# Performance work log

Measured on AMD Instinct MI355X. Metric: run time of the kernel, lower is better.

## Reference

```python
import jax, jax.numpy as jnp
from jax import lax

D_MODEL = 1024
BATCH = 1
SEQ = 16384
DEPTH = 2

N_EVEN = (DEPTH + 1) // 2
N_ODD = DEPTH // 2

LRU_WIDTH = 512
LRU_BLOCKS = 8
LRU_BLOCK = LRU_WIDTH // LRU_BLOCKS
LRU_CONV = 4
LRU_C = 8.0

MLA_HEADS = 8
Q_LORA = 256
KV_LORA = 128
QK_NOPE = 64
QK_ROPE = 32
V_HEAD = 64
ROPE_THETA = 10000.0
Q_BLOCK = 128

EVEN_IN = 2 * LRU_WIDTH + Q_LORA + KV_LORA + QK_ROPE
EVEN_MIX = LRU_WIDTH + MLA_HEADS * V_HEAD

M_HEADS = 4
M_QK = 128
M_V = 256
M_CHUNK = 64
GATE_CAP = 15.0
ODD_IN = 2 * M_HEADS * M_QK + 2 * M_HEADS * M_V + 2 * M_HEADS
ODD_MIX = M_HEADS * M_V

D_FF = 2816
FFN_CONV = 3
EPS = 1e-6


def rms_norm(x, g):
    xf = x.astype(jnp.float32)
    y = xf * lax.rsqrt(jnp.mean(xf * xf, axis=-1, keepdims=True) + EPS)
    return (y * g.astype(jnp.float32)).astype(x.dtype)


def causal_dwconv(x, w, b):
    k = w.shape[0]
    s = x.shape[1]
    xp = jnp.pad(x, ((0, 0), (k - 1, 0), (0, 0)))
    y = b
    for j in range(k):
        y = y + xp[:, j:j + s] * w[j]
    return y


def rope_cos_sin(positions):
    half = QK_ROPE // 2
    inv_freq = ROPE_THETA ** (-jnp.arange(half, dtype=jnp.float32) / half)
    ang = positions.astype(jnp.float32)[..., None] * inv_freq
    return jnp.cos(ang), jnp.sin(ang)


def apply_rope(x, cos, sin):
    x1, x2 = jnp.split(x.astype(jnp.float32), 2, axis=-1)
    return jnp.concatenate([x1 * cos - x2 * sin, x2 * cos + x1 * sin], axis=-1).astype(x.dtype)


def rg_lru(xr, gate, conv_w, conv_b, w_a, b_a, w_x, b_x, lam):
    bsz, s, _ = xr.shape
    xc = causal_dwconv(xr, conv_w, conv_b).astype(jnp.float32)
    xb = xc.reshape(bsz, s, LRU_BLOCKS, LRU_BLOCK)
    r = jax.nn.sigmoid(jnp.einsum("bsgi,gij->bsgj", xb, w_a.astype(jnp.float32)) + b_a).reshape(bsz, s, LRU_WIDTH)
    i = jax.nn.sigmoid(jnp.einsum("bsgi,gij->bsgj", xb, w_x.astype(jnp.float32)) + b_x).reshape(bsz, s, LRU_WIDTH)
    log_a = -LRU_C * r * jax.nn.softplus(-lam.astype(jnp.float32))
    a = jnp.exp(log_a)
    u = jnp.sqrt(-jnp.expm1(2.0 * log_a)) * (i * xc)

    def combine(left, right):
        a1, b1 = left
        a2, b2 = right
        return a1 * a2, a2 * b1 + b2

    _, h = lax.associative_scan(combine, (a, u), axis=1)
    return (h * jax.nn.gelu(gate.astype(jnp.float32))).astype(xr.dtype)


def causal_attention(q, k, v):
    bsz, s, h, dq = q.shape
    nb = s // Q_BLOCK
    qb = jnp.moveaxis(q.reshape(bsz, nb, Q_BLOCK, h, dq), 1, 0)
    key_idx = jnp.arange(s)
    neg = jnp.finfo(jnp.float32).min

    def one_block(args):
        blk, qi = args
        sc = jnp.einsum("bqhd,bkhd->bhqk", qi, k).astype(jnp.float32)
        q_idx = blk * Q_BLOCK + jnp.arange(Q_BLOCK)
        sc = jnp.where(key_idx[None, :] <= q_idx[:, None], sc, neg)
        p = jax.nn.softmax(sc, axis=-1).astype(v.dtype)
        return jnp.einsum("bhqk,bkhd->bqhd", p, v)

    out = lax.map(one_block, (jnp.arange(nb), qb))
    return jnp.moveaxis(out, 0, 1).reshape(bsz, s, h, v.shape[-1])


def mla(q_lat, kv_lat, k_rope, positions, q_norm_g, w_qb, kv_norm_g, w_kvb):
    bsz, s, _ = q_lat.shape
    q = (rms_norm(q_lat, q_norm_g) @ w_qb).reshape(bsz, s, MLA_HEADS, QK_NOPE + QK_ROPE)
    kv = (rms_norm(kv_lat, kv_norm_g) @ w_kvb).reshape(bsz, s, MLA_HEADS, QK_NOPE + V_HEAD)
    k_nope, v = kv[..., :QK_NOPE], kv[..., QK_NOPE:]
    cos, sin = rope_cos_sin(positions)
    q_pe = apply_rope(q[..., QK_NOPE:], cos[:, :, None, :], sin[:, :, None, :])
    k_pe = apply_rope(k_rope, cos, sin)
    scale = (QK_NOPE + QK_ROPE) ** -0.5
    q_full = jnp.concatenate([q[..., :QK_NOPE], q_pe], axis=-1) * scale
    k_full = jnp.concatenate([k_nope, jnp.broadcast_to(k_pe[:, :, None, :], (bsz, s, MLA_HEADS, QK_ROPE))], axis=-1)
    out = causal_attention(q_full, k_full, v)
    return out.reshape(bsz, s, MLA_HEADS * V_HEAD)


def even_mixer(h, positions, w_in, lru_conv_w, lru_conv_b, lru_w_a, lru_b_a, lru_w_x, lru_b_x, lru_lambda,
               q_norm_g, w_qb, kv_norm_g, w_kvb, w_out):
    z = h @ w_in
    c1 = LRU_WIDTH
    c2 = 2 * LRU_WIDTH
    c3 = c2 + Q_LORA
    c4 = c3 + KV_LORA
    xr, gate, q_lat, kv_lat, k_rope = jnp.split(z, [c1, c2, c3, c4], axis=-1)
    y_lru = rg_lru(xr, gate, lru_conv_w, lru_conv_b, lru_w_a, lru_b_a, lru_w_x, lru_b_x, lru_lambda)
    y_mla = mla(q_lat, kv_lat, k_rope, positions, q_norm_g, w_qb, kv_norm_g, w_kvb)
    return jnp.concatenate([y_lru, y_mla.astype(y_lru.dtype)], axis=-1) @ w_out


def chunk_view(t, nc):
    bsz, s, h = t.shape[:3]
    t = t.reshape(bsz, nc, M_CHUNK, h, *t.shape[3:])
    return jnp.moveaxis(t, (1, 3), (0, 2))


def mlstm(q, k, v, i_pre, f_pre):
    bsz, s, h, dk = q.shape
    dv = v.shape[-1]
    nc = s // M_CHUNK
    q = q * dk ** -0.5
    log_f = jax.nn.log_sigmoid(f_pre)
    causal = jnp.tril(jnp.ones((M_CHUNK, M_CHUNK), dtype=bool))

    def step(carry, inp):
        c_st, n_st, m_st = carry
        qc, kc, vc, ic, fc = inp
        b = jnp.cumsum(fc, axis=-1)
        d = jnp.where(causal, b[..., :, None] - b[..., None, :] + ic[..., None, :], -jnp.inf)
        inter = b + m_st[..., None]
        m_t = jnp.maximum(inter, jnp.max(d, axis=-1))
        w = jnp.exp(d - m_t[..., None])
        g = jnp.exp(inter - m_t)
        sc = jnp.einsum("bhtd,bhsd->bhts", qc, kc) * w
        num = g[..., None] * jnp.einsum("bhtd,bhde->bhte", qc, c_st) + jnp.einsum("bhts,bhse->bhte", sc, vc)
        den = g * jnp.einsum("bhtd,bhd->bht", qc, n_st) + jnp.sum(sc, axis=-1)
        h_out = num / jnp.maximum(jnp.abs(den), jnp.exp(-m_t))[..., None]
        b_last = b[..., -1]
        w_end = b_last[..., None] - b + ic
        m_new = jnp.maximum(b_last + m_st, jnp.max(w_end, axis=-1))
        g_end = jnp.exp(b_last + m_st - m_new)
        w_s = jnp.exp(w_end - m_new[..., None])
        c_new = g_end[..., None, None] * c_st + jnp.einsum("bhs,bhsd,bhse->bhde", w_s, kc, vc)
        n_new = g_end[..., None] * n_st + jnp.einsum("bhs,bhsd->bhd", w_s, kc)
        return (c_new, n_new, m_new), h_out

    init = (jnp.zeros((bsz, h, dk, dv), jnp.float32), jnp.zeros((bsz, h, dk), jnp.float32),
            jnp.zeros((bsz, h), jnp.float32))
    xs = (chunk_view(q, nc), chunk_view(k, nc), chunk_view(v, nc), chunk_view(i_pre, nc), chunk_view(log_f, nc))
    _, hs = lax.scan(step, init, xs)
    return jnp.moveaxis(hs, (0, 2), (1, 3)).reshape(bsz, s, h, dv)


def soft_cap(t):
    return GATE_CAP * jnp.tanh(t / GATE_CAP)


def odd_mixer(h, w_in, b_igate, b_fgate, out_norm_g, w_out):
    bsz, s, _ = h.shape
    z = (h @ w_in).astype(jnp.float32)
    c1 = M_HEADS * M_QK
    c2 = 2 * c1
    c3 = c2 + M_HEADS * M_V
    c4 = c3 + M_HEADS * M_V
    c5 = c4 + M_HEADS
    q, k, v, o, ig, fg = jnp.split(z, [c1, c2, c3, c4, c5], axis=-1)
    ig = soft_cap(ig + b_igate.astype(jnp.float32))
    fg = soft_cap(fg + b_fgate.astype(jnp.float32))
    hh = mlstm(q.reshape(bsz, s, M_HEADS, M_QK), k.reshape(bsz, s, M_HEADS, M_QK),
               v.reshape(bsz, s, M_HEADS, M_V), ig, fg)
    hh = hh * lax.rsqrt(jnp.mean(hh * hh, axis=-1, keepdims=True) + EPS)
    y = hh.reshape(bsz, s, ODD_MIX) * out_norm_g.astype(jnp.float32) * jax.nn.sigmoid(o)
    return y.astype(h.dtype) @ w_out


def conv_ffn(h, w_up, conv_w, conv_b, w_down):
    u = causal_dwconv(h @ w_up, conv_w, conv_b)
    g, val = jnp.split(u, 2, axis=-1)
    return (jax.nn.silu(g) * val) @ w_down


def setup_inputs(seed: int = 0) -> dict:
    key = jax.random.key(seed)
    ks = iter(jax.random.split(key, 40))

    def w(shape, fan_in):
        return jax.random.normal(next(ks), shape, jnp.float32) * fan_in ** -0.5

    def gain(shape):
        return 1.0 + 0.05 * jax.random.normal(next(ks), shape, jnp.float32)

    def bias(shape, scale=0.02):
        return scale * jax.random.normal(next(ks), shape, jnp.float32)

    x = jax.random.normal(next(ks), (BATCH, SEQ, D_MODEL), jnp.float32)
    positions = jnp.broadcast_to(jnp.arange(SEQ, dtype=jnp.int32)[None, :], (BATCH, SEQ))
    a_init = jax.random.uniform(next(ks), (N_EVEN, LRU_WIDTH), jnp.float32, minval=0.9, maxval=0.999)
    lru_lambda = jnp.log(a_init) - jnp.log1p(-a_init)
    return {
        "x": x,
        "positions": positions,
        "e_norm_g": gain((N_EVEN, D_MODEL)),
        "e_w_in": w((N_EVEN, D_MODEL, EVEN_IN), D_MODEL),
        "e_lru_conv_w": w((N_EVEN, LRU_CONV, LRU_WIDTH), LRU_CONV),
        "e_lru_conv_b": bias((N_EVEN, LRU_WIDTH)),
        "e_lru_w_a": w((N_EVEN, LRU_BLOCKS, LRU_BLOCK, LRU_BLOCK), LRU_BLOCK),
        "e_lru_b_a": bias((N_EVEN, LRU_BLOCKS, LRU_BLOCK)),
        "e_lru_w_x": w((N_EVEN, LRU_BLOCKS, LRU_BLOCK, LRU_BLOCK), LRU_BLOCK),
        "e_lru_b_x": bias((N_EVEN, LRU_BLOCKS, LRU_BLOCK)),
        "e_lru_lambda": lru_lambda,
        "e_q_norm_g": gain((N_EVEN, Q_LORA)),
        "e_w_qb": w((N_EVEN, Q_LORA, MLA_HEADS * (QK_NOPE + QK_ROPE)), Q_LORA),
        "e_kv_norm_g": gain((N_EVEN, KV_LORA)),
        "e_w_kvb": w((N_EVEN, KV_LORA, MLA_HEADS * (QK_NOPE + V_HEAD)), KV_LORA),
        "e_w_out": w((N_EVEN, EVEN_MIX, D_MODEL), EVEN_MIX),
        "o_norm_g": gain((N_ODD, D_MODEL)),
# ... rest of the reference not shown
```

## Files before the change

kernel.hip:

```cpp
#include <hip/hip_runtime.h>
#include <hip/hip_cooperative_groups.h>
#include <cstdio>
#include <cstdint>
namespace cg = cooperative_groups;

typedef unsigned short bf16_t;
typedef short bf16x8 __attribute__((ext_vector_type(8)));
typedef short s16x4 __attribute__((ext_vector_type(4)));
typedef float f32x2 __attribute__((ext_vector_type(2)));
typedef float f32x4 __attribute__((ext_vector_type(4)));
typedef float f32x16 __attribute__((ext_vector_type(16)));
typedef unsigned u32x2 __attribute__((ext_vector_type(2)));
typedef unsigned u32x4 __attribute__((ext_vector_type(4)));
typedef __bf16 bf16x2_t __attribute__((ext_vector_type(2)));
#define LAS __attribute__((address_space(3)))
#define DI __device__ __forceinline__

constexpr int S = 16384;
constexpr float EPS = 1e-6f;
constexpr float LOG2E = 1.4426950408889634f;

constexpr size_t O_W1T = 0;
constexpr size_t O_WQT = O_W1T + (size_t)1536 * 1024 * 2;
constexpr size_t O_WKT = O_WQT + (size_t)768 * 256 * 2;
// ... 8 lines not shown
constexpr size_t O_WO2T = O_WOINT + (size_t)3072 * 1024 * 2;
constexpr size_t O_ROWSS = O_WO2T + (size_t)1024 * 1024 * 2;
constexpr size_t O_RSQ = O_ROWSS + (size_t)5 * S * 4;
constexpr size_t O_RSKV = O_RSQ + (size_t)S * 4;
constexpr size_t O_CSTAB = O_RSKV + (size_t)S * 4;
constexpr size_t O_CHA = O_CSTAB + (size_t)S * 32 * 4;
constexpr size_t O_CHH = O_CHA + (size_t)256 * 512 * 4;
constexpr size_t O_GB = O_CHH + (size_t)256 * 512 * 4;
constexpr size_t O_GE = O_GB + (size_t)4 * S * 4;
constexpr size_t O_GPM = O_GE + (size_t)4 * S * 4;
constexpr size_t O_BL = O_GPM + (size_t)4 * S * 4;
constexpr size_t O_ML = O_BL + 4096;
constexpr size_t O_MST = O_ML + 4096;
constexpr size_t O_NST = O_MST + 4096;
constexpr size_t O_BAR = O_NST + (size_t)256 * 4 * 128 * 4;
constexpr size_t BAR_BYTES = 16384;
constexpr size_t O_XB = O_BAR + BAR_BYTES;
constexpr size_t XB_ROWS = 16648;
constexpr size_t O_ARENA = O_XB + XB_ROWS * 2048;
constexpr size_t O_Z = O_ARENA;
constexpr size_t O_XC = O_Z + (size_t)S * 1536 * 2;
constexpr size_t O_QB = O_XC + (size_t)S * 512 * 2;
constexpr size_t O_KB = O_QB + (size_t)8 * S * 96 * 2;
constexpr size_t O_VT = O_KB + (size_t)8 * S * 96 * 2;
constexpr size_t O_MIX = O_VT + (size_t)512 * S * 2;
constexpr size_t O_END0 = O_MIX + (size_t)S * 1024 * 2;
constexpr size_t O_ACT = O_ARENA;
constexpr size_t O_RI = O_XB;
constexpr size_t O_CST = O_XB;
constexpr size_t O_QOK = O_CST + (size_t)256 * 4 * 256 * 128 * 2;
constexpr size_t O_KVT = O_QOK + (size_t)S * 2048 * 2;
constexpr size_t O_END1 = O_KVT + (size_t)1536 * S * 2;
constexpr size_t WS_NEED = (O_END0 > O_END1 ? O_END0 : O_END1);
static_assert(WS_NEED <= (size_t)268435456, "workspace");
static_assert(O_QOK >= O_ARENA, "QOK must not overlap XB");
static_assert(O_ACT + (size_t)(S + 240) * 2816 * 2 <= (size_t)268435456, "act");

constexpr int LDS_BYTES = 147456;

struct Args {
    const float* in[28];
    float* out;
    unsigned char* ws;
    int pad; int pad2;
};

struct ArgP { const __attribute__((address_space(4))) Args* p;
    DI const float* in(int i) const { return p->in[i]; } DI float* out() const { return p->out; } DI unsigned char* ws() const { return p->ws; } };
DI unsigned pk2(float lo, float hi) { f32x2 v = {lo, hi}; bf16x2_t b = __builtin_convertvector(v, bf16x2_t); return __builtin_bit_cast(unsigned, b); }
DI bf16_t f2bf(float f) { return (bf16_t)(pk2(f, 0.f) & 0xffffu); }
DI int ltid(int wv) { asm volatile("" : "+s"(wv)); int l = __builtin_amdgcn_mbcnt_hi(~0u, __builtin_amdgcn_mbcnt_lo(~0u, 0u)); return wv * 64 + l; }
DI int lbid() { int t = blockIdx.x; asm volatile("" : "+s"(t)); return t; }
DI float bf2f(bf16_t b) { return __uint_as_float(((unsigned)b) << 16); }
DI float bflo(unsigned u) { return __uint_as_float(u << 16); }
DI float bfhi(unsigned u) { return __uint_as_float(u & 0xffff0000u); }
DI float wave_sum(float v) {
#pragma unroll
    for (int o = 1; o < 64; o <<= 1) v += __shfl_xor(v, o);
    return v;
}
DI float fexp(float x) { return __builtin_amdgcn_exp2f(x * LOG2E); }
DI float sigmoidf_(float x) { return __builtin_amdgcn_rcpf(1.f + fexp(-x)); }
DI int crow(int r, int hi) { return (r & 3) + 8 * (r >> 2) + 4 * hi; }
DI float rs_from_ss(float ss) { return rsqrtf(ss * (1.f / 1024.f) + EPS); }

namespace pg8 {
constexpr int BM = 256, BK = 64, HALF = 128, HTB = HALF * BK * 2, STAGE_BYTES = 8 * HTB, NXCD = 8, WGM = 8;
DI int lds_byte(int r, int c) { const int st = (r >> 4) * 2 + (c >> 5), rr = r & 15, cc = c & 31, ob = rr * 64 + cc * 2; return st * 1024 + (ob ^ (((ob >> 9) & 1) << 5)); }
DI void stage_rc(int b, int& R, int& C) { const int st = b / 1024, sb = b % 1024, swz = sb ^ (((sb >> 9) & 1) << 5); R = (st >> 1) * 16 + swz / 64; C = (st & 1) * 32 + (swz % 64) / 2; }
DI int perm32(int rho) { const int n = rho >> 4, i = rho & 15; return 8 * (i >> 2) + 4 * n + (i & 3); }
struct Unit { int pm, pn; };
struct StaticOrder {
    int nM, nN, nwg, G, c;
    DI void init(int nM_, int nN_, int G_, int c_) { nM = nM_; nN = nN_; nwg = nM * nN; G = G_; c = c_; }
    DI bool next(int i, Unit& u) const {
        const long L = (long)i * G + c; if (L >= nwg) return false;
        int wgid = (int)L; { const int q = nwg / NXCD, r = nwg % NXCD, xcd = wgid % NXCD, off = wgid / NXCD; wgid = (xcd < r ? xcd * (q + 1) : r * (q + 1) + (xcd - r) * q) + off; }
        const int nig = WGM * nN, gid = wgid / nig, fm = gid * WGM, gsz = (nM - fm) < WGM ? (nM - fm) : WGM;
        u.pm = fm + ((wgid % nig) % gsz); u.pn = (wgid % nig) / gsz; return true;
    }
};

template <bool AMAP, class Epi>
DI void gemm_phase(int wv, LAS unsigned char* lds, const bf16_t* A, int lda, const bf16_t* Bt, int ldb, int K_, int nM, int nN, const Epi& E) {
    int K = K_; asm volatile("" : "+s"(K));
    const int tid = ltid(wv), wid = __builtin_amdgcn_readfirstlane(tid >> 6), lane = tid & 63, wr = wid >> 2, wc = wid & 3, fr = lane & 15, fq = lane >> 4;
    const int nt = K / BK;
    StaticOrder SO; SO.init(nM, nN, (int)gridDim.x, lbid());
    int voffA[2], voffB[2];
#pragma unroll
    for (int i = 0; i < 2; ++i) { int R, C; stage_rc(tid * 16 + i * 8192, R, C); const int Rb = (R & ~31) + perm32(R & 31);
        const int Ra = AMAP ? (62 * (R >> 6) + (R & 63) - 2) : R;
        voffA[i] = (Ra * lda + C) * 2; voffB[i] = (Rb * ldb + C) * 2; }
    const size_t kstep = (size_t)(BK * 2);
    const size_t hstepA = (size_t)(AMAP ? 124 : 128) * lda * 2, hstepB = (size_t)HALF * ldb * 2;
    const size_t tstepA = 2 * hstepA, tstepB = 2 * hstepB;
    const unsigned ldsw = (unsigned)wid * 1024u;
    const int aoff = lds_byte(wr * 64 + fr, fq * 8), boff = lds_byte(wc * 32 + fr, fq * 8);
#define PG8_SA(b, h) (((b) * 2 + (h)) * HTB)
#define PG8_SB(b, h) ((4 + (b) * 2 + (h)) * HTB)
#define PG8_STAGE(bufoff, gbase, voff) do { _Pragma("unroll") for (int _i = 0; _i < 2; ++_i) \
        __builtin_amdgcn_global_load_lds((const unsigned*)((const char*)(gbase) + (long)(voff)[_i]), (LAS unsigned*)(lds + (bufoff) + ldsw + _i * 8192), 16, 0, 0); } while (0)
#define PG8_LDA(dst, b, h) do { _Pragma("unroll") for (int m = 0; m < 4; ++m) _Pragma("unroll") for (int k = 0; k < 2; ++k) dst[m][k] = *(const LAS bf16x8*)(lds + PG8_SA(b, h) + aoff + m * 2048 + k * 1024); } while (0)
#define PG8_LDB(dst, b, h) do { _Pragma("unroll") for (int n = 0; n < 2; ++n) _Pragma("unroll") for (int k = 0; k < 2; ++k) dst[n][k] = *(const LAS bf16x8*)(lds + PG8_SB(b, h) + boff + n * 2048 + k * 1024); } while (0)
#define PG8_MMA(ai, bj, At, Bt_) do { __builtin_amdgcn_s_setprio(1); _Pragma("unroll") for (int m = 0; m < 4; ++m) _Pragma("unroll") for (int n = 0; n < 2; ++n) _Pragma("unroll") for (int k = 0; k < 2; ++k) \
        acc[ai][bj][m][n] = __builtin_amdgcn_mfma_f32_16x16x32_bf16(Bt_[n][k], At[m][k], acc[ai][bj][m][n], 0, 0, 0); __builtin_amdgcn_s_setprio(0); } while (0)
#define PG8_WAIT_V(n) asm volatile("s_waitcnt vmcnt(" #n ")" ::: "memory")
#define PG8_WAIT_L(n) asm volatile("s_waitcnt lgkmcnt(" #n ")" ::: "memory")
#define PG8_BAR __builtin_amdgcn_s_barrier()
#define PG8_SCHED __builtin_amdgcn_sched_barrier(0)
    Unit cur, nxt; int ui = 0;
    if (!SO.next(0, cur)) return;
    f32x4 acc[2][2][4][2];
#pragma unroll
    for (int a = 0; a < 2; ++a)
#pragma unroll
        for (int b = 0; b < 2; ++b)
#pragma unroll
            for (int m = 0; m < 4; ++m)
#pragma unroll
                for (int n = 0; n < 2; ++n) acc[a][b][m][n] = (f32x4){0.f, 0.f, 0.f, 0.f};
    bf16x8 At[4][2], B0[2][2], B1[2][2];
    const char* cA = (const char*)A + (size_t)cur.pm * tstepA; const char* cB = (const char*)Bt + (size_t)cur.pn * tstepB;
    PG8_STAGE(PG8_SB(0, 0), cB, voffB); PG8_STAGE(PG8_SA(0, 0), cA, voffA); PG8_STAGE(PG8_SB(0, 1), cB + hstepB, voffB); PG8_STAGE(PG8_SA(0, 1), cA + hstepA, voffA);
    if (wr == 1) PG8_BAR;
    PG8_WAIT_V(4); PG8_BAR;
    PG8_STAGE(PG8_SB(1, 0), cB + kstep, voffB); PG8_STAGE(PG8_SA(1, 0), cA + kstep, voffA); PG8_STAGE(PG8_SB(1, 1), cB + hstepB + kstep, voffB);
    PG8_WAIT_V(6); PG8_BAR;
    for (;;) {
        const bool has_next = SO.next(ui + 1, nxt);
        const char* nA = has_next ? (const char*)A + (size_t)nxt.pm * tstepA : cA; const char* nB = has_next ? (const char*)Bt + (size_t)nxt.pn * tstepB : cB;
        for (int t = 0; t < nt; t += 2) {
            const bool last = (t == nt - 2);
            const char* a1 = cA + (size_t)(t + 1) * kstep;
            const char* a2 = last ? nA : cA + (size_t)(t + 2) * kstep; const char* b2 = last ? nB : cB + (size_t)(t + 2) * kstep;
            const char* a3 = a2 + kstep; const char* b3 = b2 + kstep;
            PG8_LDB(B0, 0, 0); PG8_SCHED; PG8_LDA(At, 0, 0); PG8_STAGE(PG8_SA(1, 1), a1 + hstepA, voffA);
            PG8_WAIT_L(8); PG8_BAR; PG8_WAIT_L(0); PG8_MMA(0, 0, At, B0); PG8_BAR; PG8_SCHED;
            PG8_LDB(B1, 0, 1); PG8_STAGE(PG8_SB(0, 0), b2, voffB);
            PG8_BAR; PG8_WAIT_L(0); PG8_MMA(0, 1, At, B1); PG8_BAR;
            PG8_LDA(At, 0, 1); PG8_STAGE(PG8_SA(0, 0), a2, voffA);
            PG8_BAR; PG8_WAIT_L(0); PG8_MMA(1, 0, At, B0); PG8_BAR; PG8_SCHED;
            PG8_STAGE(PG8_SB(0, 1), b2 + hstepB, voffB);
            PG8_WAIT_V(6); PG8_BAR; PG8_MMA(1, 1, At, B1); PG8_BAR;
            PG8_LDB(B0, 1, 0); PG8_SCHED; PG8_LDA(At, 1, 0); PG8_STAGE(PG8_SA(0, 1), a2 + hstepA, voffA);
            PG8_WAIT_L(8); PG8_BAR; PG8_WAIT_L(0); PG8_MMA(0, 0, At, B0); PG8_BAR; PG8_SCHED;
            PG8_LDB(B1, 1, 1); PG8_STAGE(PG8_SB(1, 0), b3, voffB);
            PG8_BAR; PG8_WAIT_L(0); PG8_MMA(0, 1, At, B1); PG8_BAR;
            PG8_LDA(At, 1, 1); PG8_STAGE(PG8_SA(1, 0), a3, voffA);
            PG8_BAR; PG8_WAIT_L(0); PG8_MMA(1, 0, At, B0); PG8_BAR; PG8_SCHED;
            PG8_STAGE(PG8_SB(1, 1), b3 + hstepB, voffB);
            PG8_WAIT_V(6); PG8_BAR; PG8_MMA(1, 1, At, B1); PG8_BAR;
        }
        E(acc, cur, wr, wc, fr, fq);
        if (!has_next) break;
#pragma unroll
        for (int a = 0; a < 2; ++a)
#pragma unroll
            for (int b = 0; b < 2; ++b)
#pragma unroll
                for (int m = 0; m < 4; ++m)
#pragma unroll
                    for (int n = 0; n < 2; ++n) acc[a][b][m][n] = (f32x4){0.f, 0.f, 0.f, 0.f};
        cur = nxt; cA = nA; cB = nB; ++ui;
    }
    PG8_WAIT_V(0);
    if (wr == 0) PG8_BAR;
    PG8_BAR;
#undef PG8_SA
#undef PG8_SB
#undef PG8_STAGE
#undef PG8_LDA
#undef PG8_LDB
#undef PG8_MMA
#undef PG8_WAIT_V
#undef PG8_WAIT_L
#undef PG8_BAR
#undef PG8_SCHED
}
}
using pg8::Unit;
typedef f32x4 AccT[2][2][4][2];

template <int SMODE> struct EpiRowBf16 {
    bf16_t* O; int ldc; const float* sc;
    DI void operator()(const AccT& acc, const Unit& u, int wr, int wc, int fr, int fq) const {
        const int row0 = u.pm * 256 + wr * 64 + fr, col0 = u.pn * 256 + wc * 32 + 8 * fq;
#pragma unroll
        for (int ai = 0; ai < 2; ++ai)
#pragma unroll
            for (int m = 0; m < 4; ++m) { const int row = row0 + ai * 128 + m * 16;
                float s = 1.f; if (SMODE == 1) s = rs_from_ss(sc[row]); if (SMODE == 2) s = sc[row];
                bf16_t* rowp = O + (size_t)row * ldc + col0;
// ... 342 lines not shown
    } while (0)
#define AT_STEPM(C0, C1, MC, N0, N1, MN, t_) do { \
        AT_WRITEK((t_) + 1); AT_WRITEV(t_); \
        __syncthreads(); \
        AT_LOADK((t_) + 2); AT_LOADV((t_) + 1); \
        AT_SM1(C0, C1, MC, t_, 0); MN = mref; AT_QK(N0, N1, (t_) + 1); AT_SM2(C0, C1, t_); \
    } while (0)
#define AT_STEPB(C0, C1, MC, N0, N1, MN, t_) do { \
        if ((t_) + 1 < NT) AT_WRITEK((t_) + 1); AT_WRITEV(t_); \
        __syncthreads(); \
        if ((t_) + 2 < NT) AT_LOADK((t_) + 2); if ((t_) + 1 < NT) AT_LOADV((t_) + 1); \
        if ((t_) + 1 <= wlim) { MN = mref; AT_QK(N0, N1, (t_) + 1); } \
        if ((t_) <= wlim) { AT_SM1(C0, C1, MC, t_, 1); AT_SM2(C0, C1, t_); } \
    } while (0)
    f32x16 pA0, pA1, pB0 = {}, pB1 = {}; float mA = 0.f, mB = 0.f;
    AT_LOADK(0); AT_WRITEK(0);
    __syncthreads();
    AT_LOADK(1); AT_LOADV(0);
    AT_QK(pA0, pA1, 0);
    int t = 0;
    for (; t < 4 * qb; t += 2) {
        AT_STEPM(pA0, pA1, mA, pB0, pB1, mB, t);
        AT_STEPM(pB0, pB1, mB, pA0, pA1, mA, t + 1);
    }
    for (; t < NT; t += 2) {
        AT_STEPB(pA0, pA1, mA, pB0, pB1, mB, t);
        AT_STEPB(pB0, pB1, mB, pA0, pA1, mA, t + 1);
    }
#undef AT_STEPM
#undef AT_STEPB
#undef AT_LOADK
#undef AT_LOADV
#undef AT_WRITEK
#undef AT_WRITEV
#undef AT_QK
#undef AT_SM1
#undef AT_SM2
    lrun += __shfl_xor(lrun, 32);
    const float inv = 1.f / lrun;
    bf16_t* op = MIX + (size_t)qg * 1024 + 512 + h * 64;
#pragma unroll
    for (int g = 0; g < 4; ++g) { const int dv = 8 * g + 4 * hi;
        u32x2 w; w.x = pk2(o0[4 * g] * inv, o0[4 * g + 1] * inv); w.y = pk2(o0[4 * g + 2] * inv, o0[4 * g + 3] * inv); *(u32x2*)(op + dv) = w;
        u32x2 w2; w2.x = pk2(o1[4 * g] * inv, o1[4 * g + 1] * inv); w2.y = pk2(o1[4 * g + 2] * inv, o1[4 * g + 3] * inv); *(u32x2*)(op + 32 + dv) = w2; }
    __syncthreads();
}
DI void phase_attn(int wv, const ArgP a, LAS unsigned char* lds) {
    unsigned char* ws = a.ws();
    const bf16_t* QB = (const bf16_t*)(ws + O_QB); const bf16_t* KB = (const bf16_t*)(ws + O_KB); const bf16_t* VT = (const bf16_t*)(ws + O_VT); bf16_t* MIX = (bf16_t*)(ws + O_MIX);
    for (int b = blockIdx.x; b < 256; b += gridDim.x) {
        const int v = (b & 7) * 32 + (b >> 3), h = v >> 5, s = v & 31;
        attn_unit(wv, h, 63 - s, QB, KB, VT, MIX, lds);
        attn_unit(wv, h, s, QB, KB, VT, MIX, lds);
    }
}

DI void phase_m_gates(int wv, const ArgP a, LAS unsigned char* lds) {
    unsigned char* ws = a.ws(); const int tid = ltid(wv), wave = tid >> 6, lane = tid & 63;
    const float* HF = a.out(); const float* rowss = (const float*)(ws + O_ROWSS) + 2 * S;
    const float* Wg = a.in(17); const float* gn = a.in(16);
    LAS float* wgs = (LAS float*)lds;
    LAS float* pre = (LAS float*)(lds + 32768);
    float* GB = (float*)(ws + O_GB); float* GE = (float*)(ws + O_GE); float* GPM = (float*)(ws + O_GPM);
    float* BL = (float*)(ws + O_BL); float* ML = (float*)(ws + O_ML);
    for (int e = tid; e < 8192; e += 512) { const int k = e >> 3, j = e & 7; wgs[e] = Wg[(size_t)k * 3080 + 3072 + j] * gn[k]; }
    __syncthreads();
    for (int c = blockIdx.x; c < 256; c += gridDim.x) {
#pragma unroll 4
        for (int i = 0; i < 8; ++i) { const int t = c * 64 + wave * 8 + i;
            float acc[8];
#pragma unroll
            for (int j = 0; j < 8; ++j) acc[j] = 0.f;
#pragma unroll
            for (int jj = 0; jj < 4; ++jj) { const int k0 = jj * 256 + lane * 4; const f32x4 hv = *(const f32x4*)(HF + (size_t)t * 1024 + k0);
#pragma unroll
                for (int kk = 0; kk < 4; ++kk) { const f32x4 w0 = *(const LAS f32x4*)(wgs + (k0 + kk) * 8), w1 = *(const LAS f32x4*)(wgs + (k0 + kk) * 8 + 4);
                    acc[0] += hv[kk] * w0[0]; acc[1] += hv[kk] * w0[1]; acc[2] += hv[kk] * w0[2]; acc[3] += hv[kk] * w0[3];
                    acc[4] += hv[kk] * w1[0]; acc[5] += hv[kk] * w1[1]; acc[6] += hv[kk] * w1[2]; acc[7] += hv[kk] * w1[3]; } }
            const float rs = rs_from_ss(rowss[t]);
#pragma unroll
            for (int j = 0; j < 8; ++j) { const float v = wave_sum(acc[j]) * rs; if (lane == j) pre[(wave * 8 + i) * 8 + j] = v; }
        }
        __syncthreads();
        if (tid < 4) { const int h = tid; const float bi = a.in(18)[h], bfg = a.in(19)[h];
            float b = 0.f, pm = -1e30f;
            for (int i = 0; i < 64; ++i) {
                const float ig = 15.f * tanhf((pre[i * 8 + h] + bi) * (1.f / 15.f));
                const float fg = 15.f * tanhf((pre[i * 8 + 4 + h] + bfg) * (1.f / 15.f));
                const float lf = -log1pf(expf(-fg));
                b += lf; const float e = ig - b; pm = fmaxf(pm, e);
                const size_t o = (size_t)h * S + c * 64 + i; GB[o] = b; GE[o] = e; GPM[o] = pm; }
            BL[c * 4 + h] = b; ML[c * 4 + h] = b + pm; }
        __syncthreads();
    }
}
DI void phase_m_dc(int wv, const ArgP a) {
    unsigned char* ws = a.ws(); const int tid = ltid(wv), lane = tid & 63, r32 = lane & 31, hi = lane >> 5; const int w = __builtin_amdgcn_readfirstlane(tid >> 6);
    const float* BL = (const float*)(ws + O_BL); const float* ML = (const float*)(ws + O_ML); float* NST = (float*)(ws + O_NST);
    const float* GE = (const float*)(ws + O_GE); const bf16_t* KVT = (const bf16_t*)(ws + O_KVT); bf16_t* CST = (bf16_t*)(ws + O_CST);
    for (int u = blockIdx.x; u < 1024; u += gridDim.x) {
        const int c = u >> 2, h = u & 3; const size_t t0 = (size_t)c * 64;
        const float emax = ML[c * 4 + h] - BL[c * 4 + h];
        bf16x8 bfr[4];
        { const bf16_t* vp = KVT + (size_t)(512 + h * 256 + 32 * w + r32) * S + t0 + 8 * hi; const float* gp = GE + (size_t)h * S + t0 + 8 * hi;
#pragma unroll
          for (int ks = 0; ks < 4; ++ks) { const u32x4 v = *(const u32x4*)(vp + 16 * ks); const f32x4 e0 = *(const f32x4*)(gp + 16 * ks), e1 = *(const f32x4*)(gp + 16 * ks + 4);
              u32x4 o; o.x = pk2(bflo(v.x) * fexp(e0[0] - emax), bfhi(v.x) * fexp(e0[1] - emax)); o.y = pk2(bflo(v.y) * fexp(e0[2] - emax), bfhi(v.y) * fexp(e0[3] - emax));
              o.z = pk2(bflo(v.z) * fexp(e1[0] - emax), bfhi(v.z) * fexp(e1[1] - emax)); o.w = pk2(bflo(v.w) * fexp(e1[2] - emax), bfhi(v.w) * fexp(e1[3] - emax));
              bfr[ks] = __builtin_bit_cast(bf16x8, o); } }
        const bf16_t* kp = KVT + (size_t)(h * 128 + r32) * S + t0 + 8 * hi;
        bf16_t* op = CST + ((size_t)(c * 4 + h) * 256 + 32 * w + r32) * 128 + 4 * hi;
#pragma unroll
        for (int rb = 0; rb < 4; ++rb) { f32x16 acc = {};
#pragma unroll
            for (int ks = 0; ks < 4; ++ks) { const bf16x8 ka = *(const bf16x8*)(kp + (size_t)(32 * rb) * S + 16 * ks); acc = __builtin_amdgcn_mfma_f32_32x32x16_bf16(ka, bfr[ks], acc, 0, 0, 0); }
#pragma unroll
            for (int g = 0; g < 4; ++g) { u32x2 o; o.x = pk2(acc[4 * g], acc[4 * g + 1]); o.y = pk2(acc[4 * g + 2], acc[4 * g + 3]); *(u32x2*)(op + 32 * rb + 8 * g) = o; } }
        if (tid < 128) { const bf16_t* kr = KVT + (size_t)(h * 128 + tid) * S + t0; const float* gp = GE + (size_t)h * S + t0; float s = 0.f;
#pragma unroll
            for (int p = 0; p < 8; ++p) { const u32x4 v = *(const u32x4*)(kr + 8 * p); const f32x4 e0 = *(const f32x4*)(gp + 8 * p), e1 = *(const f32x4*)(gp + 8 * p + 4);
                s += bflo(v.x) * fexp(e0[0] - emax) + bfhi(v.x) * fexp(e0[1] - emax) + bflo(v.y) * fexp(e0[2] - emax) + bfhi(v.y) * fexp(e0[3] - emax)
                   + bflo(v.z) * fexp(e1[0] - emax) + bfhi(v.z) * fexp(e1[1] - emax) + bflo(v.w) * fexp(e1[2] - emax) + bfhi(v.w) * fexp(e1[3] - emax); }
            NST[(size_t)(c * 4 + h) * 128 + tid] = s; }
    }
}
DI void phase_m_comb(int wv, const ArgP a, LAS unsigned char* lds, int dry) {
    unsigned char* ws = a.ws(); const int tid = ltid(wv);
    const float* BL = (const float*)(ws + O_BL); const float* ML = (const float*)(ws + O_ML); float* MST = (float*)(ws + O_MST); float* NST = (float*)(ws + O_NST);
    bf16_t* CST = (bf16_t*)(ws + O_CST);
    LAS float* bls = (LAS float*)lds; LAS float* mls = bls + 1024; LAS float* ga = mls + 1024; LAS float* gb = ga + 1024;
    for (int e = tid; e < 1024; e += 512) { bls[e] = BL[e]; mls[e] = ML[e]; }
    __syncthreads();
    if (tid < 4) { const int h = tid; float m = 0.f;
        for (int c = 0; c < 256; ++c) { const float bl = bls[c * 4 + h], ml = mls[c * 4 + h]; const float mn = fmaxf(bl + m, ml);
            ga[c * 4 + h] = fexp(bl + m - mn); gb[c * 4 + h] = fexp(ml - mn);
            if (blockIdx.x == 0 && !dry) MST[c * 4 + h] = m;
            m = mn; } }
    __syncthreads();
    for (int eb = blockIdx.x; eb < 129; eb += gridDim.x) {
        if (eb < 128) { const int h = eb >> 5; unsigned* p = (unsigned*)(CST + (size_t)h * 32768 + (size_t)(eb & 31) * 1024 + 2 * tid); float C0 = 0.f, C1 = 0.f;
            for (int c = 0; c < 256; c += 32) { unsigned d[32];
#pragma unroll
                for (int k = 0; k < 32; ++k) d[k] = p[(size_t)(c + k) * 65536];
#pragma unroll
                for (int k = 0; k < 32; ++k) { if (!dry) p[(size_t)(c + k) * 65536] = pk2(C0, C1); const float a_ = ga[(c + k) * 4 + h], b_ = gb[(c + k) * 4 + h]; C0 = a_ * C0 + b_ * bflo(d[k]); C1 = a_ * C1 + b_ * bfhi(d[k]); } }
        } else { const int h = tid >> 7; float* p = NST + tid; float C = 0.f;
            for (int c = 0; c < 256; c += 8) { float d[8];
#pragma unroll
                for (int k = 0; k < 8; ++k) d[k] = p[(size_t)(c + k) * 512];
#pragma unroll
                for (int k = 0; k < 8; ++k) { if (!dry) p[(size_t)(c + k) * 512] = C; C = ga[(c + k) * 4 + h] * C + gb[(c + k) * 4 + h] * d[k]; } } }
    }
    __syncthreads();
}
constexpr int MC_QROW = 272, MC_SROW = 144;
constexpr int MC_QS = 0, MC_KS = 64 * MC_QROW, MC_SC = 2 * 64 * MC_QROW, MC_F = MC_SC + 64 * MC_SROW;
DI void phase_m_out(int wv, const ArgP a, LAS unsigned char* lds, int dry) {
    unsigned char* ws = a.ws(); const int tid = ltid(wv), lane = tid & 63, r32 = lane & 31, hi = lane >> 5; const int w = __builtin_amdgcn_readfirstlane(tid >> 6);
    bf16_t* QOK = (bf16_t*)(ws + O_QOK); const bf16_t* KVT = (const bf16_t*)(ws + O_KVT); const bf16_t* CST = (const bf16_t*)(ws + O_CST);
    const float* GB = (const float*)(ws + O_GB); const float* GE = (const float*)(ws + O_GE); const float* GPM = (const float*)(ws + O_GPM);
    const float* MST = (const float*)(ws + O_MST); const float* NST = (const float*)(ws + O_NST); const float* ong = a.in(20);
    LAS unsigned char* Qs = lds + MC_QS; LAS unsigned char* Ks = lds + MC_KS; LAS unsigned char* Sc = lds + MC_SC;
    LAS float* F = (LAS float*)(lds + MC_F);
    LAS float* f_b = F, *f_e = F + 64, *f_m = F + 128, *f_g = F + 192, *f_qn = F + 256, *f_ps = F + 320  , *f_n = F + 576  , *f_part = F + 704  ;
    for (int u = blockIdx.x; u < 1024; u += gridDim.x) {
        const int c = u >> 2, h = u & 3; const size_t t0 = (size_t)c * 64;
        for (int e = tid; e < 1024; e += 512) { const int r = e >> 4, p = e & 15;
            *(LAS u32x4*)(Qs + r * MC_QROW + p * 16) = *(const u32x4*)(QOK + (t0 + r) * 2048 + h * 128 + p * 8);
            *(LAS u32x4*)(Ks + r * MC_QROW + p * 16) = *(const u32x4*)(QOK + (t0 + r) * 2048 + 1536 + h * 128 + p * 8); }
        if (tid < 64) { const float mstv = MST[c * 4 + h]; const float b = GB[(size_t)h * S + t0 + tid], e = GE[(size_t)h * S + t0 + tid], pm = GPM[(size_t)h * S + t0 + tid];
            const float m = b + fmaxf(mstv, pm); f_b[tid] = b; f_e[tid] = e; f_m[tid] = m; f_g[tid] = fexp(b + mstv - m); }
        if (tid >= 64 && tid < 192) f_n[tid - 64] = NST[(size_t)(c * 4 + h) * 128 + tid - 64];
        __syncthreads();
        if (w < 4) {
            const int sb = w & 1, tb = w >> 1; const int tl = 32 * tb + r32;
            f32x16 x = {};
#pragma unroll
            for (int ks = 0; ks < 8; ++ks) {
                const bf16x8 ka = *(const LAS bf16x8*)(Ks + (32 * sb + r32) * MC_QROW + (16 * ks + 8 * hi) * 2);
                const bf16x8 qb = *(const LAS bf16x8*)(Qs + tl * MC_QROW + (16 * ks + 8 * hi) * 2);
                x = __builtin_amdgcn_mfma_f32_32x32x16_bf16(ka, qb, x, 0, 0, 0); }
            const float bt = f_b[tl], mt = f_m[tl]; float ps = 0.f;
#pragma unroll
            for (int g = 0; g < 4; ++g) { float v[4];
#pragma unroll
                for (int j = 0; j < 4; ++j) { const int sl = 32 * sb + 8 * g + 4 * hi + j; const float wgt = (sl <= tl) ? fexp(bt + f_e[sl] - mt) : 0.f; v[j] = x[4 * g + j] * wgt; ps += v[j]; }
                u32x2 o; o.x = pk2(v[0], v[1]); o.y = pk2(v[2], v[3]);
                *(LAS u32x2*)(Sc + tl * MC_SROW + (32 * sb + 8 * g + 4 * hi) * 2) = o; }
            f_ps[(sb * 2 + hi) * 64 + tl] = ps;
        } else {
            const int tl = 16 * (w - 4) + (lane >> 2), qq = lane & 3; float s = 0.f;
#pragma unroll
            for (int p = 0; p < 4; ++p) { const u32x4 v = *(const LAS u32x4*)(Qs + tl * MC_QROW + (32 * qq + 8 * p) * 2); LAS float* np = f_n + 32 * qq + 8 * p;
                s += bflo(v.x) * np[0] + bfhi(v.x) * np[1] + bflo(v.y) * np[2] + bfhi(v.y) * np[3] + bflo(v.z) * np[4] + bfhi(v.z) * np[5] + bflo(v.w) * np[6] + bfhi(v.w) * np[7]; }
            s += __shfl_xor(s, 1); s += __shfl_xor(s, 2);
            if (qq == 0) f_qn[tl] = s;
        }
        __syncthreads();
        f32x16 acc0 = {}, acc1 = {};
        { const bf16_t* cp = CST + ((size_t)(c * 4 + h) * 256 + 32 * w + r32) * 128 + 8 * hi;
#pragma unroll
          for (int ks = 0; ks < 8; ++ks) { const bf16x8 ca = *(const bf16x8*)(cp + 16 * ks);
              const bf16x8 q0 = *(const LAS bf16x8*)(Qs + r32 * MC_QROW + (16 * ks + 8 * hi) * 2), q1 = *(const LAS bf16x8*)(Qs + (32 + r32) * MC_QROW + (16 * ks + 8 * hi) * 2);
              acc0 = __builtin_amdgcn_mfma_f32_32x32x16_bf16(ca, q0, acc0, 0, 0, 0); acc1 = __builtin_amdgcn_mfma_f32_32x32x16_bf16(ca, q1, acc1, 0, 0, 0); } }
        const float g0 = f_g[r32], g1 = f_g[32 + r32];
#pragma unroll
        for (int r = 0; r < 16; ++r) { acc0[r] *= g0; acc1[r] *= g1; }
        { const bf16_t* vp = KVT + (size_t)(512 + h * 256 + 32 * w + r32) * S + t0 + 8 * hi;
#pragma unroll
          for (int ks = 0; ks < 4; ++ks) { const bf16x8 va = *(const bf16x8*)(vp + 16 * ks);
              const bf16x8 s0 = *(const LAS bf16x8*)(Sc + r32 * MC_SROW + (16 * ks + 8 * hi) * 2), s1 = *(const LAS bf16x8*)(Sc + (32 + r32) * MC_SROW + (16 * ks + 8 * hi) * 2);
              acc0 = __builtin_amdgcn_mfma_f32_32x32x16_bf16(va, s0, acc0, 0, 0, 0); acc1 = __builtin_amdgcn_mfma_f32_32x32x16_bf16(va, s1, acc1, 0, 0, 0); } }
        float inv[2];
#pragma unroll
        for (int tb = 0; tb < 2; ++tb) { const int tl = 32 * tb + r32;
            const float den = f_g[tl] * f_qn[tl] + f_ps[tl] + f_ps[64 + tl] + f_ps[128 + tl] + f_ps[192 + tl];
            inv[tb] = 1.f / fmaxf(fabsf(den), fexp(-f_m[tl])); }
        float ss0 = 0.f, ss1 = 0.f;
#pragma unroll
        for (int r = 0; r < 16; ++r) { acc0[r] *= inv[0]; acc1[r] *= inv[1]; ss0 += acc0[r] * acc0[r]; ss1 += acc1[r] * acc1[r]; }
        ss0 += __shfl_xor(ss0, 32); ss1 += __shfl_xor(ss1, 32);
        if (hi == 0) { f_part[w * 64 + r32] = ss0; f_part[w * 64 + 32 + r32] = ss1; }
        __syncthreads();
        float rn[2];
#pragma unroll
        for (int tb = 0; tb < 2; ++tb) { float s = 0.f;
#pragma unroll
            for (int ww = 0; ww < 8; ++ww) s += f_part[ww * 64 + 32 * tb + r32];
// ... 50 lines not shown
        if (sum == G) break;
        __builtin_amdgcn_s_sleep(1);
        if ((++sp & 255u) == 0u) { if (xb_ld(&bar[XB_TMO])) break; if (sp > XB_SPIN_CAP) { atomicAdd(&bar[XB_TMO], 1u); break; } }
    }
    nloc = mine > 0u ? mine : 1u; nx = cnt > 0u ? cnt : 1u;
}
DI void xcd_barrier(int wv, unsigned* bar, volatile LAS unsigned* st) {
    asm volatile("s_waitcnt vmcnt(0)" ::: "memory");
    __syncthreads();
    if (ltid(wv) == 0) {
        const unsigned x = xb_xcc_id();
        __builtin_amdgcn_s_waitcnt(0);
        unsigned nloc = st[0], nx = st[1];
        if (nloc == 0u) { xcd_barrier_complete(bar, x, nloc, nx); st[0] = nloc; st[1] = nx; }
        const unsigned old = xb_add(&bar[XB_XSUB(x)], 1u);
        const unsigned gen = old / nloc;
        if (old + 1u == (gen + 1u) * nloc) {
            __builtin_amdgcn_fence(__ATOMIC_RELEASE, "agent");
            asm volatile("s_waitcnt vmcnt(0)" ::: "memory");
            const unsigned og = xb_add(&bar[XB_TOP], 1u);
            const unsigned tg = og / nx;
            if (og + 1u == (tg + 1u) * nx) xb_add(&bar[XB_TOPGEN], 1u);
            else XB_SPIN(xb_ld(&bar[XB_TOPGEN]) == tg, bar);
            __builtin_amdgcn_fence(__ATOMIC_ACQUIRE, "agent");
            xb_add(&bar[XB_XGEN(x)], 1u);
            asm volatile("s_waitcnt vmcnt(0)" ::: "memory");
        } else {
            XB_SPIN(xb_ld(&bar[XB_XGEN(x)]) == gen, bar);
            __builtin_amdgcn_fence(__ATOMIC_ACQUIRE, "agent");
            asm volatile("s_waitcnt vmcnt(0)" ::: "memory");
        }
    }
    __syncthreads();
}
DI ArgP getargs() { ArgP r; r.p = (const __attribute__((address_space(4))) Args*)__builtin_amdgcn_kernarg_segment_ptr(); asm volatile("" : "+s"(r.p)); return r; }
#define WSB (getargs().ws())
#define XBP ((bf16_t*)(getargs().ws() + O_XB) + 2 * 1024)
#define RSS ((float*)(getargs().ws() + O_ROWSS))
#define HFP (getargs().out())
__global__ void __launch_bounds__(512, 2) fwd_kernel(Args a_unused) {
    extern __shared__ __attribute__((aligned(16))) unsigned char shm[];
    LAS unsigned char* lds = (LAS unsigned char*)shm;
    const int wv = __builtin_amdgcn_readfirstlane(threadIdx.x >> 6);
#define BARW ((unsigned*)(getargs().ws() + O_BAR))
#define BARST ((volatile LAS unsigned*)(lds + 139264))
#define GSYNC() xcd_barrier(wv, BARW, BARST)
    { unsigned* barw0 = BARW; if (threadIdx.x == 0) { BARST[0] = 0u; BARST[1] = 0u; (void)xb_add(&barw0[XB_XCNT(xb_xcc_id())], 1u); } }
    if (getargs().p->pad == 0x7fffffff) cg::this_grid().sync();

#if !(DIS & (1u << 0))
    for (int rep_ = 0; rep_ < ((REP >> 0) & 1u) + 1; ++rep_) { const int dry_ = rep_ < (int)((REP >> 0) & 1u); (void)dry_;
    phase_prologue(wv, getargs(), lds, dry_ ? PROPART : 7);
    }
#endif
    GSYNC();
#if !(DIS & (1u << 1))
    for (int rep_ = 0; rep_ < ((REP >> 1) & 1u) + 1; ++rep_) { const int dry_ = rep_ < (int)((REP >> 1) & 1u); (void)dry_;
    { EpiRowBf16<1> E{(bf16_t*)(WSB + O_Z), 1536, RSS};
      pg8::gemm_phase<false>(wv, lds, XBP, 1024, (const bf16_t*)(WSB + O_W1T), 1024, 1024, 64, 6, E); }
    }
#endif
    GSYNC();
#if !(DIS & (1u << 2))
    for (int rep_ = 0; rep_ < ((REP >> 2) & 1u) + 1; ++rep_) { const int dry_ = rep_ < (int)((REP >> 2) & 1u); (void)dry_;
    phase_l0_prep(wv, getargs());
    }
#endif
    GSYNC();
#if !(DIS & (1u << 3))
    for (int rep_ = 0; rep_ < ((REP >> 3) & 1u) + 1; ++rep_) { const int dry_ = rep_ < (int)((REP >> 3) & 1u); (void)dry_;
    { EpiRowBf16<0> E{(bf16_t*)(WSB + O_RI), 1024, nullptr};
      pg8::gemm_phase<false>(wv, lds, (const bf16_t*)(WSB + O_XC), 512, (const bf16_t*)(WSB + O_WRIT), 512, 512, 64, 4, E); }
    }
#endif
#if !(DIS & (1u << 4))
    for (int rep_ = 0; rep_ < ((REP >> 4) & 1u) + 1; ++rep_) { const int dry_ = rep_ < (int)((REP >> 4) & 1u); (void)dry_;
    { EpiQ E{(bf16_t*)(WSB + O_QB), (const float*)(WSB + O_RSQ), (const float*)(WSB + O_CSTAB)};
      pg8::gemm_phase<false>(wv, lds, (const bf16_t*)(WSB + O_Z) + 1024, 1536, (const bf16_t*)(WSB + O_WQT), 256, 256, 64, 3, E); }
    }
#endif
#if !(DIS & (1u << 5))
    for (int rep_ = 0; rep_ < ((REP >> 5) & 1u) + 1; ++rep_) { const int dry_ = rep_ < (int)((REP >> 5) & 1u); (void)dry_;
    { EpiK E{(bf16_t*)(WSB + O_KB), (const float*)(WSB + O_RSKV)};
      pg8::gemm_phase<false>(wv, lds, (const bf16_t*)(WSB + O_Z) + 1280, 1536, (const bf16_t*)(WSB + O_WKT), 256, 256, 64, 2, E); }
    }
#endif
#if !(DIS & (1u << 6))
    for (int rep_ = 0; rep_ < ((REP >> 6) & 1u) + 1; ++rep_) { const int dry_ = rep_ < (int)((REP >> 6) & 1u); (void)dry_;
    { EpiColBf16<2> E{(bf16_t*)(WSB + O_VT), S, (const float*)(WSB + O_RSKV)};
      pg8::gemm_phase<false>(wv, lds, (const bf16_t*)(WSB + O_WVT), 256, (const bf16_t*)(WSB + O_Z) + 1280, 1536, 256, 2, 64, E); }
    }
#endif
    GSYNC();
#if !(DIS & (1u << 7))
    for (int rep_ = 0; rep_ < ((REP >> 7) & 1u) + 1; ++rep_) { const int dry_ = rep_ < (int)((REP >> 7) & 1u); (void)dry_;
    phase_lru_s1(wv, getargs());
    }
#endif
    GSYNC();
#if !(DIS & (1u << 8))
    for (int rep_ = 0; rep_ < ((REP >> 8) & 1u) + 1; ++rep_) { const int dry_ = rep_ < (int)((REP >> 8) & 1u); (void)dry_;
    phase_lru_s3(wv, getargs());
    }
#endif
#if !(DIS & (1u << 9))
    for (int rep_ = 0; rep_ < ((REP >> 9) & 1u) + 1; ++rep_) { const int dry_ = rep_ < (int)((REP >> 9) & 1u); (void)dry_;
    phase_attn(wv, getargs(), lds);
    }
#endif
    GSYNC();
#if !(DIS & (1u << 10))
    for (int rep_ = 0; rep_ < ((REP >> 10) & 1u) + 1; ++rep_) { const int dry_ = rep_ < (int)((REP >> 10) & 1u); (void)dry_;
    { EpiRes E{getargs().in(0), HFP, XBP, RSS + 1 * S, dry_};
      pg8::gemm_phase<false>(wv, lds, (const bf16_t*)(WSB + O_MIX), 1024, (const bf16_t*)(WSB + O_WO1T), 1024, 1024, 64, 4, E); }
    }
#endif
    GSYNC();
#if !(DIS & (1u << 11))
    for (int rep_ = 0; rep_ < ((REP >> 11) & 1u) + 1; ++rep_) { const int dry_ = rep_ < (int)((REP >> 11) & 1u); (void)dry_;
    { EpiUp E{(bf16_t*)(WSB + O_ACT), RSS + 1 * S, getargs().in(24), getargs().in(25), lds + 131072};
      pg8::gemm_phase<true>(wv, lds, XBP, 1024, (const bf16_t*)(WSB + O_WUPT), 1024, 1024, 67, 22, E); }
    }
#endif
    GSYNC();
#if !(DIS & (1u << 12))
    for (int rep_ = 0; rep_ < ((REP >> 12) & 1u) + 1; ++rep_) { const int dry_ = rep_ < (int)((REP >> 12) & 1u); (void)dry_;
    { EpiRes E{HFP, HFP, XBP, RSS + 2 * S, dry_};
      pg8::gemm_phase<false>(wv, lds, (const bf16_t*)(WSB + O_ACT), 2816, (const bf16_t*)(WSB + O_WDNT), 2816, 2816, 64, 4, E); }
    }
#endif
    GSYNC();
#if !(DIS & (1u << 13))
    for (int rep_ = 0; rep_ < ((REP >> 13) & 1u) + 1; ++rep_) { const int dry_ = rep_ < (int)((REP >> 13) & 1u); (void)dry_;
    { EpiRowBf16<1> E{(bf16_t*)(WSB + O_QOK), 2048, RSS + 2 * S};
      pg8::gemm_phase<false>(wv, lds, XBP, 1024, (const bf16_t*)(WSB + O_WOINT), 1024, 1024, 64, 8, E); }
    }
#endif
#if !(DIS & (1u << 14))
    for (int rep_ = 0; rep_ < ((REP >> 14) & 1u) + 1; ++rep_) { const int dry_ = rep_ < (int)((REP >> 14) & 1u); (void)dry_;
    { EpiColBf16<1> E{(bf16_t*)(WSB + O_KVT), S, RSS + 2 * S};
      pg8::gemm_phase<false>(wv, lds, (const bf16_t*)(WSB + O_WOINT) + (size_t)1536 * 1024, 1024, XBP, 1024, 1024, 6, 64, E); }
    }
#endif
#if !(DIS & (1u << 15))
    for (int rep_ = 0; rep_ < ((REP >> 15) & 1u) + 1; ++rep_) { const int dry_ = rep_ < (int)((REP >> 15) & 1u); (void)dry_;
    phase_m_gates(wv, getargs(), lds);
    }
#endif
    GSYNC();
#if !(DIS & (1u << 16))
    for (int rep_ = 0; rep_ < ((REP >> 16) & 1u) + 1; ++rep_) { const int dry_ = rep_ < (int)((REP >> 16) & 1u); (void)dry_;
    phase_m_dc(wv, getargs());
    }
#endif
    GSYNC();
#if !(DIS & (1u << 22))
    for (int rep_ = 0; rep_ < ((REP >> 22) & 1u) + 1; ++rep_) { const int dry_ = rep_ < (int)((REP >> 22) & 1u); (void)dry_;
    phase_m_comb(wv, getargs(), lds, dry_);
    }
#endif
    GSYNC();
#if !(DIS & (1u << 17))
    for (int rep_ = 0; rep_ < ((REP >> 17) & 1u) + 1; ++rep_) { const int dry_ = rep_ < (int)((REP >> 17) & 1u); (void)dry_;
    phase_m_out(wv, getargs(), lds, dry_);
    }
#endif
    GSYNC();
#if !(DIS & (1u << 18))
    for (int rep_ = 0; rep_ < ((REP >> 18) & 1u) + 1; ++rep_) { const int dry_ = rep_ < (int)((REP >> 18) & 1u); (void)dry_;
    { EpiRes E{HFP, HFP, XBP, RSS + 3 * S, dry_};
      pg8::gemm_phase<false>(wv, lds, (const bf16_t*)(WSB + O_QOK) + 512, 2048, (const bf16_t*)(WSB + O_WO2T), 1024, 1024, 64, 4, E); }
    }
#endif
// ... 46 lines not shown
```

Baseline: 1.878 ms.

## Parallelize mLSTM gate scans with wave shuffles and rotate GEMM block assignment

Replaces the serial 4-thread loops over 64 positions (per-chunk gate cumsum/running max) and over 256 chunks (cross-chunk max-state scan) with wave-level shuffle prefix scans. The latter uses an associative (sum, max-plus) operator with 4 elements per lane. Also rotates the static block-to-tile assignment for the K and V GEMM phases so those phases start on different workgroups than the preceding Q phase, switches GEMM load offsets to unsigned 32-bit with a pre-adjusted A base, and doubles the state-recurrence load batch from 32 to 64. The scans cut serial latency on a few threads while other waves idle, at the cost of more register pressure from the larger batch.

```diff
diff --git a/kernel.hip b/kernel.hip
--- a/kernel.hip
+++ b/kernel.hip
@@ -114,16 +114,16 @@
 };
 
 template <bool AMAP, class Epi>
-DI void gemm_phase(int wv, LAS unsigned char* lds, const bf16_t* A, int lda, const bf16_t* Bt, int ldb, int K_, int nM, int nN, const Epi& E) {
+DI void gemm_phase(int wv, LAS unsigned char* lds, const bf16_t* A, int lda, const bf16_t* Bt, int ldb, int K_, int nM, int nN, const Epi& E, int rot = 0) {
     int K = K_; asm volatile("" : "+s"(K));
     const int tid = ltid(wv), wid = __builtin_amdgcn_readfirstlane(tid >> 6), lane = tid & 63, wr = wid >> 2, wc = wid & 3, fr = lane & 15, fq = lane >> 4;
     const int nt = K / BK;
-    StaticOrder SO; SO.init(nM, nN, (int)gridDim.x, lbid());
-    int voffA[2], voffB[2];
+    StaticOrder SO; { int c_ = lbid() - rot; if (c_ < 0) c_ += (int)gridDim.x; SO.init(nM, nN, (int)gridDim.x, c_); }
+    unsigned voffA[2], voffB[2];
 #pragma unroll
     for (int i = 0; i < 2; ++i) { int R, C; stage_rc(tid * 16 + i * 8192, R, C); const int Rb = (R & ~31) + perm32(R & 31);
         const int Ra = AMAP ? (62 * (R >> 6) + (R & 63) - 2) : R;
-        voffA[i] = (Ra * lda + C) * 2; voffB[i] = (Rb * ldb + C) * 2; }
+        voffA[i] = (unsigned)((Ra + (AMAP ? 2 : 0)) * lda + C) * 2u; voffB[i] = (unsigned)(Rb * ldb + C) * 2u; }
     const size_t kstep = (size_t)(BK * 2);
     const size_t hstepA = (size_t)(AMAP ? 124 : 128) * lda * 2, hstepB = (size_t)HALF * ldb * 2;
     const size_t tstepA = 2 * hstepA, tstepB = 2 * hstepB;
@@ -132,7 +132,7 @@
 #define PG8_SA(b, h) (((b) * 2 + (h)) * HTB)
 #define PG8_SB(b, h) ((4 + (b) * 2 + (h)) * HTB)
 #define PG8_STAGE(bufoff, gbase, voff) do { _Pragma("unroll") for (int _i = 0; _i < 2; ++_i) \
-        __builtin_amdgcn_global_load_lds((const unsigned*)((const char*)(gbase) + (long)(voff)[_i]), (LAS unsigned*)(lds + (bufoff) + ldsw + _i * 8192), 16, 0, 0); } while (0)
+        __builtin_amdgcn_global_load_lds((const unsigned*)((const char*)(gbase) + (voff)[_i]), (LAS unsigned*)(lds + (bufoff) + ldsw + _i * 8192), 16, 0, 0); } while (0)
 #define PG8_LDA(dst, b, h) do { _Pragma("unroll") for (int m = 0; m < 4; ++m) _Pragma("unroll") for (int k = 0; k < 2; ++k) dst[m][k] = *(const LAS bf16x8*)(lds + PG8_SA(b, h) + aoff + m * 2048 + k * 1024); } while (0)
 #define PG8_LDB(dst, b, h) do { _Pragma("unroll") for (int n = 0; n < 2; ++n) _Pragma("unroll") for (int k = 0; k < 2; ++k) dst[n][k] = *(const LAS bf16x8*)(lds + PG8_SB(b, h) + boff + n * 2048 + k * 1024); } while (0)
 #define PG8_MMA(ai, bj, At, Bt_) do { __builtin_amdgcn_s_setprio(1); _Pragma("unroll") for (int m = 0; m < 4; ++m) _Pragma("unroll") for (int n = 0; n < 2; ++n) _Pragma("unroll") for (int k = 0; k < 2; ++k) \
@@ -141,6 +141,7 @@
 #define PG8_WAIT_L(n) asm volatile("s_waitcnt lgkmcnt(" #n ")" ::: "memory")
 #define PG8_BAR __builtin_amdgcn_s_barrier()
 #define PG8_SCHED __builtin_amdgcn_sched_barrier(0)
+    if (AMAP) A -= 2 * lda;
     Unit cur, nxt; int ui = 0;
     if (!SO.next(0, cur)) return;
     f32x4 acc[2][2][4][2];
@@ -649,15 +650,17 @@
             for (int j = 0; j < 8; ++j) { const float v = wave_sum(acc[j]) * rs; if (lane == j) pre[(wave * 8 + i) * 8 + j] = v; }
         }
         __syncthreads();
-        if (tid < 4) { const int h = tid; const float bi = a.in(18)[h], bfg = a.in(19)[h];
-            float b = 0.f, pm = -1e30f;
-            for (int i = 0; i < 64; ++i) {
-                const float ig = 15.f * tanhf((pre[i * 8 + h] + bi) * (1.f / 15.f));
-                const float fg = 15.f * tanhf((pre[i * 8 + 4 + h] + bfg) * (1.f / 15.f));
-                const float lf = -log1pf(expf(-fg));
-                b += lf; const float e = ig - b; pm = fmaxf(pm, e);
-                const size_t o = (size_t)h * S + c * 64 + i; GB[o] = b; GE[o] = e; GPM[o] = pm; }
-            BL[c * 4 + h] = b; ML[c * 4 + h] = b + pm; }
+        if (wave < 4) { const int h = wave; const float bi = a.in(18)[h], bfg = a.in(19)[h];
+            const float ig = 15.f * tanhf((pre[lane * 8 + h] + bi) * (1.f / 15.f));
+            const float fg = 15.f * tanhf((pre[lane * 8 + 4 + h] + bfg) * (1.f / 15.f));
+            float b = -log1pf(expf(-fg));
+#pragma unroll
+            for (int o = 1; o < 64; o <<= 1) { const float v = __shfl_up(b, o); if (lane >= o) b += v; }
+            const float e = ig - b; float pm = e;
+#pragma unroll
+            for (int o = 1; o < 64; o <<= 1) { const float v = __shfl_up(pm, o); if (lane >= o) pm = fmaxf(pm, v); }
+            const size_t o_ = (size_t)h * S + c * 64 + lane; GB[o_] = b; GE[o_] = e; GPM[o_] = pm;
+            if (lane == 63) { BL[c * 4 + h] = b; ML[c * 4 + h] = b + pm; } }
         __syncthreads();
     }
 }
@@ -698,19 +701,28 @@
     LAS float* bls = (LAS float*)lds; LAS float* mls = bls + 1024; LAS float* ga = mls + 1024; LAS float* gb = ga + 1024;
     for (int e = tid; e < 1024; e += 512) { bls[e] = BL[e]; mls[e] = ML[e]; }
     __syncthreads();
-    if (tid < 4) { const int h = tid; float m = 0.f;
-        for (int c = 0; c < 256; ++c) { const float bl = bls[c * 4 + h], ml = mls[c * 4 + h]; const float mn = fmaxf(bl + m, ml);
+    if (tid < 256) { const int h = tid >> 6, l = tid & 63;
+        float a_ = 0.f, b_ = -1e30f;
+#pragma unroll
+        for (int k = 0; k < 4; ++k) { const float bl = bls[(4 * l + k) * 4 + h], ml = mls[(4 * l + k) * 4 + h]; a_ += bl; b_ = fmaxf(b_ + bl, ml); }
+        float pa = a_, pb = b_;
+#pragma unroll
+        for (int o = 1; o < 64; o <<= 1) { const float qa = __shfl_up(pa, o), qb = __shfl_up(pb, o); if (l >= o) { pb = fmaxf(qb + pa, pb); pa = qa + pa; } }
+        float ea = __shfl_up(pa, 1), eb_ = __shfl_up(pb, 1); if (l == 0) { ea = 0.f; eb_ = -1e30f; }
+        float m = fmaxf(0.f + ea, eb_);
+#pragma unroll
+        for (int k = 0; k < 4; ++k) { const int c = 4 * l + k; const float bl = bls[c * 4 + h], ml = mls[c * 4 + h]; const float mn = fmaxf(bl + m, ml);
             ga[c * 4 + h] = fexp(bl + m - mn); gb[c * 4 + h] = fexp(ml - mn);
             if (blockIdx.x == 0 && !dry) MST[c * 4 + h] = m;
             m = mn; } }
     __syncthreads();
     for (int eb = blockIdx.x; eb < 129; eb += gridDim.x) {
         if (eb < 128) { const int h = eb >> 5; unsigned* p = (unsigned*)(CST + (size_t)h * 32768 + (size_t)(eb & 31) * 1024 + 2 * tid); float C0 = 0.f, C1 = 0.f;
-            for (int c = 0; c < 256; c += 32) { unsigned d[32];
-#pragma unroll
-                for (int k = 0; k < 32; ++k) d[k] = p[(size_t)(c + k) * 65536];
-#pragma unroll
-                for (int k = 0; k < 32; ++k) { if (!dry) p[(size_t)(c + k) * 65536] = pk2(C0, C1); const float a_ = ga[(c + k) * 4 + h], b_ = gb[(c + k) * 4 + h]; C0 = a_ * C0 + b_ * bflo(d[k]); C1 = a_ * C1 + b_ * bfhi(d[k]); } }
+            for (int c = 0; c < 256; c += 64) { unsigned d[64];
+#pragma unroll
+                for (int k = 0; k < 64; ++k) d[k] = p[(size_t)(c + k) * 65536];
+#pragma unroll
+                for (int k = 0; k < 64; ++k) { if (!dry) p[(size_t)(c + k) * 65536] = pk2(C0, C1); const float a_ = ga[(c + k) * 4 + h], b_ = gb[(c + k) * 4 + h]; C0 = a_ * C0 + b_ * bflo(d[k]); C1 = a_ * C1 + b_ * bfhi(d[k]); } }
         } else { const int h = tid >> 7; float* p = NST + tid; float C = 0.f;
             for (int c = 0; c < 256; c += 8) { float d[8];
 #pragma unroll
@@ -927,13 +939,13 @@
 #if !(DIS & (1u << 5))
     for (int rep_ = 0; rep_ < ((REP >> 5) & 1u) + 1; ++rep_) { const int dry_ = rep_ < (int)((REP >> 5) & 1u); (void)dry_;
     { EpiK E{(bf16_t*)(WSB + O_KB), (const float*)(WSB + O_RSKV)};
-      pg8::gemm_phase<false>(wv, lds, (const bf16_t*)(WSB + O_Z) + 1280, 1536, (const bf16_t*)(WSB + O_WKT), 256, 256, 64, 2, E); }
+      pg8::gemm_phase<false>(wv, lds, (const bf16_t*)(WSB + O_Z) + 1280, 1536, (const bf16_t*)(WSB + O_WKT), 256, 256, 64, 2, E, 192); }
     }
 #endif
 #if !(DIS & (1u << 6))
     for (int rep_ = 0; rep_ < ((REP >> 6) & 1u) + 1; ++rep_) { const int dry_ = rep_ < (int)((REP >> 6) & 1u); (void)dry_;
     { EpiColBf16<2> E{(bf16_t*)(WSB + O_VT), S, (const float*)(WSB + O_RSKV)};
-      pg8::gemm_phase<false>(wv, lds, (const bf16_t*)(WSB + O_WVT), 256, (const bf16_t*)(WSB + O_Z) + 1280, 1536, 256, 2, 64, E); }
+      pg8::gemm_phase<false>(wv, lds, (const bf16_t*)(WSB + O_WVT), 256, (const bf16_t*)(WSB + O_Z) + 1280, 1536, 256, 2, 64, E, 64); }
     }
 #endif
     GSYNC();
```

Measured after the change: 1.797 ms. -4.3%, faster.
